# Kernel tuning notes

Measured on AMD Instinct MI355X. Metric: run time of the kernel, lower is better.

The kernel has to match this reference:

```python
"""Hybrid decoder layer with parallel head groups (Hymba-style integration).

Per layer (pre-RMSNorm, plain residual adds):
  1. mixing sub-layer: one combined input projection D_MODEL -> 4096 columns,
     partitioned into [diff-attn Q | diff-attn K | diff-attn V | pooling input].
     Head group A: causal differential attention (4 heads, NoPE).
     Head group B: causal multi-scale pooling mixer (4 channel groups, windows 2/4/8/16).
     Outputs concatenated over head groups -> one output projection.
  2. cross-attention sub-layer: 4 heads into 256 memory tokens.
  3. dense SwiGLU channel mixer.
Final RMSNorm.

Inputs:  x (BATCH, SEQ, D_MODEL) float32, mem (BATCH, 256, D_MODEL) float32, weights.
Output:  (BATCH, SEQ, D_MODEL).
"""
import math
import jax, jax.numpy as jnp
from jax import lax

D_MODEL = 2048
BATCH = 2
SEQ = 16384
DEPTH = 1

MEM_LEN = 256
D_ATTN = D_MODEL // 2
D_POOL = D_MODEL - D_ATTN
DIFF_HEAD_DIM = 128
N_DIFF_HEADS = D_ATTN // (2 * DIFF_HEAD_DIM)
D_IN = 3 * D_ATTN + D_POOL
POOL_WINDOWS = (2, 4, 8, 16)
N_POOL_GROUPS = len(POOL_WINDOWS)
POOL_GROUP_DIM = D_POOL // N_POOL_GROUPS
N_XATTN_HEADS = 4
XATTN_HEAD_DIM = D_MODEL // N_XATTN_HEADS
D_FF = -(-8 * D_MODEL // (3 * 256)) * 256
Q_BLOCK = 128
EPS = 1e-6
NEG_INF = -1e30


def _lambda_init(layer_idx):
    return 0.8 - 0.6 * math.exp(-0.3 * layer_idx)


def _rmsnorm(x, g):
    x32 = x.astype(jnp.float32)
    y = x32 * lax.rsqrt(jnp.mean(x32 * x32, axis=-1, keepdims=True) + EPS)
    return (y * g.astype(jnp.float32)).astype(x.dtype)


def _diff_attention(q, k, v, lam):
    """Causal differential attention, swept over 128-query blocks.
    q, k: (B, S, H, 2, d)  two query/key halves per head; v: (B, S, H, 2d); lam: scalar.
    Returns (B, S, H, 2d)."""
    B, S, H, _, d = q.shape
    nb = S // Q_BLOCK
    qh = q.transpose(0, 2, 3, 1, 4)
    kh = k.transpose(0, 2, 3, 1, 4)
    vh = v.transpose(0, 2, 1, 3)
    qb = qh.reshape(B, H, 2, nb, Q_BLOCK, d).transpose(3, 0, 1, 2, 4, 5)
    kpos = jnp.arange(S)
    scale = d ** -0.5

    def block(args):
        i, qi = args
        qpos = i * Q_BLOCK + jnp.arange(Q_BLOCK)
        s = jnp.einsum('bhmqd,bhmkd->bhmqk', qi, kh).astype(jnp.float32) * scale
        s = jnp.where(kpos[None, :] <= qpos[:, None], s, NEG_INF)
        p = jax.nn.softmax(s, axis=-1)
        wgt = p[:, :, 0] - lam * p[:, :, 1]
        return jnp.einsum('bhqk,bhkd->bhqd', wgt.astype(vh.dtype), vh)

    o = lax.map(block, (jnp.arange(nb), qb))
    return o.transpose(1, 0, 3, 2, 4).reshape(B, S, H, 2 * d)


def _multiscale_pool(u, w, scale):
    """Causal multi-scale pooling: channel group g takes the trailing mean over
    POOL_WINDOWS[g] positions (cumulative-sum form, fewer positions at the start)
    minus the token itself, then a per-group linear map and per-channel scale.
    u: (B, S, D_POOL); w: (G, Cg, Cg); scale: (D_POOL,)."""
    B, S, C = u.shape
    u32 = u.astype(jnp.float32)
    cs = jnp.concatenate([jnp.zeros((B, 1, C), jnp.float32), jnp.cumsum(u32, axis=1)], axis=1)
    csg = cs.reshape(B, S + 1, N_POOL_GROUPS, POOL_GROUP_DIM)
    ug = u32.reshape(B, S, N_POOL_GROUPS, POOL_GROUP_DIM)
    t = jnp.arange(S)
    outs = []
    for g, wl in enumerate(POOL_WINDOWS):
        upper = csg[:, 1:, g]
        lower = jnp.concatenate([jnp.zeros((B, wl - 1, POOL_GROUP_DIM), jnp.float32),
                                 csg[:, :S - wl + 1, g]], axis=1)
        cnt = jnp.minimum(t + 1, wl).astype(jnp.float32)[None, :, None]
        outs.append((upper - lower) / cnt - ug[:, :, g])
    pooled = jnp.stack(outs, axis=2).astype(u.dtype)
    mixed = jnp.einsum('bsgc,gcd->bsgd', pooled, w)
    return mixed.reshape(B, S, C) * scale


def _cross_attention(h, m, wq, wkv, wo):
    """Multi-head cross-attention from sequence h (B,S,D) into memory m (B,M,D)."""
    B, S, _ = h.shape
    M = m.shape[1]
    q = (h @ wq).reshape(B, S, N_XATTN_HEADS, XATTN_HEAD_DIM)
    kv = (m @ wkv).reshape(B, M, 2, N_XATTN_HEADS, XATTN_HEAD_DIM)
    k, v = kv[:, :, 0], kv[:, :, 1]
    s = jnp.einsum('bshd,bmhd->bhsm', q, k).astype(jnp.float32) * (XATTN_HEAD_DIM ** -0.5)
    p = jax.nn.softmax(s, axis=-1).astype(v.dtype)
    o = jnp.einsum('bhsm,bmhd->bshd', p, v).reshape(B, S, D_MODEL)
    return o @ wo


def _swiglu(h, w_gate, w_up, w_down):
    return (jax.nn.silu(h @ w_gate) * (h @ w_up)) @ w_down


def setup_inputs(seed: int = 0) -> dict:
    key = jax.random.key(seed)
    ks = jax.random.split(key, 24)

    def nrm(k, shape, s):
        return jax.random.normal(k, shape, jnp.float32) * s

    def gain(k, shape):
        return 1.0 + 0.02 * jax.random.normal(k, shape, jnp.float32)

    return {
        "x": nrm(ks[0], (BATCH, SEQ, D_MODEL), 1.0),
        "mem": nrm(ks[1], (BATCH, MEM_LEN, D_MODEL), 1.0),
        "norm_mix": gain(ks[2], (DEPTH, D_MODEL)),
        "w_in": nrm(ks[3], (DEPTH, D_MODEL, D_IN), D_MODEL ** -0.5),
        "lambda_q1": nrm(ks[4], (DEPTH, DIFF_HEAD_DIM), 0.1),
        "lambda_k1": nrm(ks[5], (DEPTH, DIFF_HEAD_DIM), 0.1),
        "lambda_q2": nrm(ks[6], (DEPTH, DIFF_HEAD_DIM), 0.1),
        "lambda_k2": nrm(ks[7], (DEPTH, DIFF_HEAD_DIM), 0.1),
        "subln": gain(ks[8], (DEPTH, 2 * DIFF_HEAD_DIM)),
        "pool_w": nrm(ks[9], (DEPTH, N_POOL_GROUPS, POOL_GROUP_DIM, POOL_GROUP_DIM), POOL_GROUP_DIM ** -0.5),
        "pool_scale": gain(ks[10], (DEPTH, D_POOL)),
        "w_o": nrm(ks[11], (DEPTH, D_MODEL, D_MODEL), D_MODEL ** -0.5),
        "norm_xattn": gain(ks[12], (DEPTH, D_MODEL)),
        "norm_mem": gain(ks[13], (DEPTH, D_MODEL)),
        "wq_x": nrm(ks[14], (DEPTH, D_MODEL, D_MODEL), D_MODEL ** -0.5),
        "wkv_x": nrm(ks[15], (DEPTH, D_MODEL, 2 * D_MODEL), D_MODEL ** -0.5),
        "wo_x": nrm(ks[16], (DEPTH, D_MODEL, D_MODEL), D_MODEL ** -0.5),
        "norm_ffn": gain(ks[17], (DEPTH, D_MODEL)),
        "w_gate": nrm(ks[18], (DEPTH, D_MODEL, D_FF), D_MODEL ** -0.5),
        "w_up": nrm(ks[19], (DEPTH, D_MODEL, D_FF), D_MODEL ** -0.5),
        "w_down": nrm(ks[20], (DEPTH, D_FF, D_MODEL), D_FF ** -0.5),
        "norm_final": gain(ks[21], (D_MODEL,)),
    }


def reference(x, mem, norm_mix, w_in, lambda_q1, lambda_k1, lambda_q2, lambda_k2,
              subln, pool_w, pool_scale, w_o, norm_xattn, norm_mem, wq_x, wkv_x,
              wo_x, norm_ffn, w_gate, w_up, w_down, norm_final):
    B, S, _ = x.shape
    for l in range(DEPTH):
        lam_init = _lambda_init(l)
        h = _rmsnorm(x, norm_mix[l])
        proj = h @ w_in[l]
        q = proj[..., :D_ATTN].reshape(B, S, N_DIFF_HEADS, 2, DIFF_HEAD_DIM)
        k = proj[..., D_ATTN:2 * D_ATTN].reshape(B, S, N_DIFF_HEADS, 2, DIFF_HEAD_DIM)
        v = proj[..., 2 * D_ATTN:3 * D_ATTN].reshape(B, S, N_DIFF_HEADS, 2 * DIFF_HEAD_DIM)
        u = proj[..., 3 * D_ATTN:]
        lam = (jnp.exp(jnp.sum(lambda_q1[l].astype(jnp.float32) * lambda_k1[l].astype(jnp.float32)))
               - jnp.exp(jnp.sum(lambda_q2[l].astype(jnp.float32) * lambda_k2[l].astype(jnp.float32)))
               + lam_init)
        o_attn = _diff_attention(q, k, v, lam)
        o_attn = (_rmsnorm(o_attn, subln[l]) * (1.0 - lam_init)).reshape(B, S, D_ATTN)
        o_pool = _multiscale_pool(u, pool_w[l], pool_scale[l])
        x = x + jnp.concatenate([o_attn, o_pool], axis=-1) @ w_o[l]
        hx = _rmsnorm(x, norm_xattn[l])
        m = _rmsnorm(mem, norm_mem[l])
        x = x + _cross_attention(hx, m, wq_x[l], wkv_x[l], wo_x[l])
        hf = _rmsnorm(x, norm_ffn[l])
        x = x + _swiglu(hf, w_gate[l], w_up[l], w_down[l])
    return _rmsnorm(x, norm_final)
```

## Files before the change

kernel.hip:

```cpp
#include <hip/hip_runtime.h>
#include <hip/hip_bf16.h>
#include <hip/hip_cooperative_groups.h>
#include <cstdio>
#include <cstdint>
namespace cg = cooperative_groups;

#ifndef PROBE_DUP
#define PROBE_DUP -1
#endif
#ifndef PROBE_SEAMS
#define PROBE_SEAMS 0
#endif
#ifndef MK_PER_PHASE
#define MK_PER_PHASE 0
#endif

constexpr int BATCH = 2, SEQ = 16384, DM = 2048, MEM = 256, DIN = 4096, DFF = 5632;
constexpr int M = BATCH * SEQ;
constexpr float EPS = 1e-6f;
constexpr float LAM_INIT = 0.2f;

namespace pg8 {
#define PG8_LAS __attribute__((address_space(3)))
typedef unsigned short bf16_t;
// ... 29 lines not shown
    __device__ bool next(int i, Unit& u) const {
        const long L = (long)i * G + c; if (L >= nwg) return false;
        int l = (int)L; u.pn = l % nN; l /= nN; u.pm = l % nM; u.z = l / nM; return true;
    }
};

__device__ __forceinline__ unsigned cvt_pk_bf16(float lo, float hi) { unsigned r; asm volatile("v_cvt_pk_bf16_f32 %0, %1, %2" : "=v"(r) : "v"(lo), "v"(hi)); return r; }

typedef f32x4 Acc[2][2][4][2];

struct EpiBf16 {
    static constexpr bool PERM = true;
    bf16_t* O; int ldc, ZH; long sOb, sOh; const float* cscale; int nsc;
    __device__ __forceinline__ void operator()(Acc& acc, const Unit& u, int wr, int wc, int fr, int fq, PG8_LAS unsigned char*) const {
        const int row0 = u.pm * BM + wr * 64 + fr, col0 = u.pn * BM + wc * 32 + 8 * fq;
        bf16_t* base = O + (size_t)(u.z / ZH) * sOb + (size_t)(u.z % ZH) * sOh;
        f32x4 sv[2][2];
#pragma unroll
        for (int bj = 0; bj < 2; ++bj)
#pragma unroll
            for (int n = 0; n < 2; ++n) sv[bj][n] = cscale ? *(const f32x4*)(cscale + (size_t)u.z * nsc + col0 + bj * HALF + 4 * n) : (f32x4){1.f, 1.f, 1.f, 1.f};
#pragma unroll
        for (int ai = 0; ai < 2; ++ai)
#pragma unroll
            for (int m = 0; m < 4; ++m) { bf16_t* rowp = base + (size_t)(row0 + ai * HALF + m * 16) * ldc + col0;
#pragma unroll
                for (int bj = 0; bj < 2; ++bj) { f32x4 v0 = acc[ai][bj][m][0] * sv[bj][0], v1 = acc[ai][bj][m][1] * sv[bj][1];
                    u32x4 w; w.x = cvt_pk_bf16(v0[0], v0[1]); w.y = cvt_pk_bf16(v0[2], v0[3]); w.z = cvt_pk_bf16(v1[0], v1[1]); w.w = cvt_pk_bf16(v1[2], v1[3]);
                    *(u32x4*)(rowp + bj * HALF) = w; } }
    }
};
template <bool BASE_BF16, bool OUT_BF16> struct EpiResX {
    static constexpr bool PERM = true;
    const void* base; void* out; int ldc;
    __device__ __forceinline__ void operator()(Acc& acc, const Unit& u, int wr, int wc, int fr, int fq, PG8_LAS unsigned char*) const {
        const int col0 = u.pn * BM + wc * 32 + 8 * fq;
#pragma unroll
        for (int ai = 0; ai < 2; ++ai)
#pragma unroll
            for (int m = 0; m < 4; ++m) { const int r = ai * HALF + wr * 64 + m * 16 + fr; const size_t off = (size_t)(u.pm * BM + r) * ldc + col0;
                f32x4 bs[2][2];
#pragma unroll
                for (int bj = 0; bj < 2; ++bj) {
                    if constexpr (BASE_BF16) { const u32x4 w = *(const u32x4*)((const bf16_t*)base + off + bj * HALF);
                        bs[bj][0] = (f32x4){__builtin_bit_cast(float, w.x << 16), __builtin_bit_cast(float, w.x & 0xffff0000u), __builtin_bit_cast(float, w.y << 16), __builtin_bit_cast(float, w.y & 0xffff0000u)};
                        bs[bj][1] = (f32x4){__builtin_bit_cast(float, w.z << 16), __builtin_bit_cast(float, w.z & 0xffff0000u), __builtin_bit_cast(float, w.w << 16), __builtin_bit_cast(float, w.w & 0xffff0000u)}; }
                    else { bs[bj][0] = *(const f32x4*)((const float*)base + off + bj * HALF); bs[bj][1] = *(const f32x4*)((const float*)base + off + bj * HALF + 4); } }
#pragma unroll
                for (int bj = 0; bj < 2; ++bj) { const f32x4 v0 = bs[bj][0] + acc[ai][bj][m][0], v1 = bs[bj][1] + acc[ai][bj][m][1];
                    if constexpr (OUT_BF16) { u32x4 w; w.x = cvt_pk_bf16(v0[0], v0[1]); w.y = cvt_pk_bf16(v0[2], v0[3]); w.z = cvt_pk_bf16(v1[0], v1[1]); w.w = cvt_pk_bf16(v1[2], v1[3]);
                        *(u32x4*)((bf16_t*)out + off + bj * HALF) = w; }
                    else { *(f32x4*)((float*)out + off + bj * HALF) = v0; *(f32x4*)((float*)out + off + bj * HALF + 4) = v1; } }
                asm volatile("" ::: "memory"); }
    }
};
struct EpiProj {
    static constexpr bool PERM = true;
    bf16_t* QKVH; bf16_t* U;
    __device__ __forceinline__ void operator()(Acc& acc, const Unit& u, int wr, int wc, int fr, int fq, PG8_LAS unsigned char*) const {
        const int row0 = u.pm * BM + wr * 64 + fr, b = (u.pm * BM) / SEQ, s0 = row0 - b * SEQ, cin = wc * 32 + 8 * fq;
#pragma unroll
        for (int ai = 0; ai < 2; ++ai)
#pragma unroll
            for (int m = 0; m < 4; ++m) {
#pragma unroll
                for (int bj = 0; bj < 2; ++bj) { const f32x4 v0 = acc[ai][bj][m][0], v1 = acc[ai][bj][m][1];
                    u32x4 w; w.x = cvt_pk_bf16(v0[0], v0[1]); w.y = cvt_pk_bf16(v0[2], v0[3]); w.z = cvt_pk_bf16(v1[0], v1[1]); w.w = cvt_pk_bf16(v1[2], v1[3]);
                    bf16_t* dst = (u.pn < 12) ? QKVH + ((size_t)(b * 24 + u.pn * 2 + bj) * SEQ + (s0 + ai * HALF + m * 16)) * 128 + cin
                                              : U + (size_t)(row0 + ai * HALF + m * 16) * 1024 + (u.pn - 12) * 256 + bj * HALF + cin;
                    *(u32x4*)dst = w; } }
    }
};
struct EpiResF32 {
    static constexpr bool PERM = false;
    const float* base; float* out; int ldc;
    __device__ __forceinline__ void operator()(Acc& acc, const Unit& u, int wr, int wc, int fr, int fq, PG8_LAS unsigned char*) const {
        const int col0 = u.pn * BM + wc * 32 + 4 * fq;
#pragma unroll
        for (int ai = 0; ai < 2; ++ai)
#pragma unroll
            for (int m = 0; m < 4; ++m) { const int r = ai * HALF + wr * 64 + m * 16 + fr; const size_t off = (size_t)(u.pm * BM + r) * ldc + col0;
                f32x4 bs[2][2];
#pragma unroll
                for (int bj = 0; bj < 2; ++bj)
#pragma unroll
                    for (int n = 0; n < 2; ++n) bs[bj][n] = *(const f32x4*)(base + off + bj * HALF + n * 16);
#pragma unroll
                for (int bj = 0; bj < 2; ++bj)
#pragma unroll
                    for (int n = 0; n < 2; ++n) *(f32x4*)(out + off + bj * HALF + n * 16) = bs[bj][n] + acc[ai][bj][m][n];
                asm volatile("" ::: "memory"); }
    }
};
struct EpiSwiGLU {
    static constexpr bool PERM = true;
    bf16_t* O; int ldc;
    __device__ __forceinline__ void operator()(Acc& acc, const Unit& u, int wr, int wc, int fr, int fq, PG8_LAS unsigned char*) const {
        const int row0 = u.pm * BM + wr * 64 + fr, col0 = u.pn * HALF + wc * 32 + 8 * fq;
#pragma unroll
        for (int ai = 0; ai < 2; ++ai)
#pragma unroll
            for (int m = 0; m < 4; ++m) { bf16_t* rowp = O + (size_t)(row0 + ai * HALF + m * 16) * ldc + col0;
                float h[8];
#pragma unroll
                for (int n = 0; n < 2; ++n)
#pragma unroll
                    for (int e = 0; e < 4; ++e) { const float gt = acc[ai][0][m][n][e], up = acc[ai][1][m][n][e];
                        const float sg = __builtin_amdgcn_rcpf(1.f + __builtin_amdgcn_exp2f(-1.4426950408889634f * gt));
                        h[n * 4 + e] = gt * sg * up; }
                u32x4 w; w.x = cvt_pk_bf16(h[0], h[1]); w.y = cvt_pk_bf16(h[2], h[3]); w.z = cvt_pk_bf16(h[4], h[5]); w.w = cvt_pk_bf16(h[6], h[7]);
                *(u32x4*)rowp = w; }
    }
};
struct EpiSoftmax {
    static constexpr bool PERM = true;
    bf16_t* O; long sOz; float sc2; int ldc;
    __device__ __forceinline__ void operator()(Acc& acc, const Unit& u, int wr, int wc, int fr, int fq, PG8_LAS unsigned char* xl) const {
        PG8_LAS float* MX = (PG8_LAS float*)xl;
        PG8_LAS float* SMv = (PG8_LAS float*)(xl + 4096);
#pragma unroll
        for (int ai = 0; ai < 2; ++ai)
#pragma unroll
            for (int m = 0; m < 4; ++m) { float mx = -3.0e38f;
#pragma unroll
                for (int bj = 0; bj < 2; ++bj)
#pragma unroll
                    for (int n = 0; n < 2; ++n) { f32x4 s = acc[ai][bj][m][n] * sc2; acc[ai][bj][m][n] = s; mx = fmaxf(mx, fmaxf(fmaxf(s[0], s[1]), fmaxf(s[2], s[3]))); }
                mx = fmaxf(mx, __shfl_xor(mx, 16)); mx = fmaxf(mx, __shfl_xor(mx, 32));
                if (fq == 0) MX[(ai * HALF + wr * 64 + m * 16 + fr) * 4 + wc] = mx; }
        asm volatile("s_waitcnt lgkmcnt(0)" ::: "memory"); __builtin_amdgcn_s_barrier(); asm volatile("" ::: "memory");
#pragma unroll
        for (int ai = 0; ai < 2; ++ai)
#pragma unroll
            for (int m = 0; m < 4; ++m) { const int r = ai * HALF + wr * 64 + m * 16 + fr;
                const f32x4 q = *(const PG8_LAS f32x4*)(MX + r * 4); const float rm = fmaxf(fmaxf(q[0], q[1]), fmaxf(q[2], q[3]));
                float sm = 0.f;
#pragma unroll
                for (int bj = 0; bj < 2; ++bj)
#pragma unroll
                    for (int n = 0; n < 2; ++n) { f32x4 s = acc[ai][bj][m][n];
#pragma unroll
                        for (int e = 0; e < 4; ++e) { s[e] = __builtin_amdgcn_exp2f(s[e] - rm); sm += s[e]; }
                        acc[ai][bj][m][n] = s; }
                sm += __shfl_xor(sm, 16); sm += __shfl_xor(sm, 32);
                if (fq == 0) SMv[r * 4 + wc] = sm; }
        asm volatile("s_waitcnt lgkmcnt(0)" ::: "memory"); __builtin_amdgcn_s_barrier(); asm volatile("" ::: "memory");
        const int row0 = u.pm * BM + wr * 64 + fr, col0 = wc * 32 + 8 * fq;
        bf16_t* base = O + (size_t)u.z * sOz;
#pragma unroll
        for (int ai = 0; ai < 2; ++ai)
#pragma unroll
            for (int m = 0; m < 4; ++m) { const int r = ai * HALF + wr * 64 + m * 16 + fr;
                const f32x4 q = *(const PG8_LAS f32x4*)(SMv + r * 4); const float inv = 1.0f / ((q[0] + q[1]) + (q[2] + q[3]));
                bf16_t* rowp = base + (size_t)(row0 + ai * HALF + m * 16) * ldc + u.pn * BM + col0;
#pragma unroll
                for (int bj = 0; bj < 2; ++bj) { const f32x4 v0 = acc[ai][bj][m][0] * inv, v1 = acc[ai][bj][m][1] * inv;
                    u32x4 w; w.x = cvt_pk_bf16(v0[0], v0[1]); w.y = cvt_pk_bf16(v0[2], v0[3]); w.z = cvt_pk_bf16(v1[0], v1[1]); w.w = cvt_pk_bf16(v1[2], v1[3]);
                    *(u32x4*)(rowp + bj * HALF) = w; } }
    }
};
// ... 483 lines not shown
}
__device__ __forceinline__ void attn_phase2(char* lds, const bf16* PROJ, bf16* O16, int G, int w, int wave) {
    for (int L = w; L < 1024; L += G)
        for (int pass = 0; pass < 2; ++pass) { const BlockRef2 cur = make_ref2(L, pass, PROJ, O16); block2(cur, lds, wave); }
}
#undef KSWZ2
#undef SBAR2
}

constexpr size_t MiB = 1u << 20;
constexpr size_t WS_WIN = 1 * MiB;
constexpr size_t WS_WO = 17 * MiB;
constexpr size_t WS_WQX = 25 * MiB;
constexpr size_t WS_WKV = 33 * MiB;
constexpr size_t WS_WOX = 49 * MiB;
constexpr size_t WS_WGU = 57 * MiB;
constexpr size_t WS_WDN = 101 * MiB;
constexpr size_t WS_WPOOL = 123 * MiB;
constexpr size_t WS_MN = 124 * MiB;
constexpr size_t WS_KX = 126 * MiB;
constexpr size_t WS_VXT = 128 * MiB;
constexpr size_t WS_HN = 144 * MiB;
constexpr size_t WS_PROJ = 272 * MiB;
constexpr size_t WS_O16 = 528 * MiB;
constexpr size_t WS_POOLED = 656 * MiB;
constexpr size_t WS_CONCAT = 720 * MiB;
constexpr size_t WS_QX = 272 * MiB;
constexpr size_t WS_PSC = 400 * MiB;
constexpr size_t WS_OX = 528 * MiB;
constexpr size_t WS_HID = 272 * MiB;
constexpr size_t WS_XB = 848 * MiB;
constexpr size_t WS_WQK = 130 * MiB;
constexpr size_t WS_WINU = 138 * MiB;
constexpr size_t WS_VWT = 976 * MiB;
constexpr size_t WS_END = 984 * MiB;

constexpr int LDS_BYTES = 147456;
constexpr int XL_OFF = 131072;
constexpr int NPHASE = 14;

typedef unsigned short bf16r;
typedef float f32x4 __attribute__((ext_vector_type(4)));
typedef unsigned v4u __attribute__((ext_vector_type(4)));
typedef unsigned v2u __attribute__((ext_vector_type(2)));
#define LAS __attribute__((address_space(3)))

__device__ __forceinline__ unsigned f2bf(float f) { unsigned u = __builtin_bit_cast(unsigned, f); return (u + 0x7fffu + ((u >> 16) & 1u)) >> 16; }
__device__ __forceinline__ unsigned pk2(float lo, float hi) { return f2bf(lo) | (f2bf(hi) << 16); }
__device__ __forceinline__ float bf2f(unsigned short b) { return __builtin_bit_cast(float, (unsigned)b << 16); }
__device__ __forceinline__ float wave_sum(float v) {
#pragma unroll
    for (int o = 1; o < 64; o <<= 1) v += __shfl_xor(v, o);
    return v;
}

__device__ __forceinline__ void transpose_item(const float* W, int N, bf16r* WT, int ldt, int k0, int n0, int drow0, LAS float* scr, int lane, const float* gn = nullptr) {
    const float gg = gn ? gn[n0 + (lane & 31)] : 1.f;
#pragma unroll 8
    for (int i = 0; i < 32; ++i) { const int kk = 2 * i + (lane >> 5); scr[kk * 33 + (lane & 31)] = W[(size_t)(k0 + kk) * N + n0 + (lane & 31)] * gg; }
    asm volatile("s_waitcnt lgkmcnt(0)" ::: "memory");
    const int c = lane & 7;
#pragma unroll
    for (int j = 0; j < 4; ++j) { const int n = (lane >> 3) + 8 * j; const LAS float* s = scr + (8 * c) * 33 + n;
        v4u o; o.x = pk2(s[0 * 33], s[1 * 33]); o.y = pk2(s[2 * 33], s[3 * 33]); o.z = pk2(s[4 * 33], s[5 * 33]); o.w = pk2(s[6 * 33], s[7 * 33]);
        *(v4u*)(WT + (size_t)(drow0 + n) * ldt + k0 + 8 * c) = o; }
    asm volatile("s_waitcnt lgkmcnt(0)" ::: "memory");
}
__device__ __forceinline__ void rms_row_bf16(const float* xrow, const float* g, bf16r* orow, int lane) {
    const f32x4* xr = (const f32x4*)xrow + lane; const f32x4* gr = (const f32x4*)g + lane;
    f32x4 v[8]; float s = 0.f;
#pragma unroll
    for (int j = 0; j < 8; ++j) { v[j] = xr[64 * j]; s += (v[j].x * v[j].x + v[j].y * v[j].y) + (v[j].z * v[j].z + v[j].w * v[j].w); }
    const float rstd = rsqrtf(wave_sum(s) * (1.f / DM) + EPS);
    v2u* o8 = (v2u*)orow + lane;
#pragma unroll
    for (int j = 0; j < 8; ++j) { const f32x4 gg = gr[64 * j]; v2u w; w.x = pk2(v[j].x * rstd * gg.x, v[j].y * rstd * gg.y); w.y = pk2(v[j].z * rstd * gg.z, v[j].w * rstd * gg.w); o8[64 * j] = w; }
}
__device__ __forceinline__ void rms_rowb_bf16(const bf16r* xrow, const float* g, bf16r* orow, int lane) {
    const v4u* xr = (const v4u*)xrow + lane; const f32x4* gr = (const f32x4*)g + 2 * lane;
    float v[4][8]; float s = 0.f;
#pragma unroll
    for (int j = 0; j < 4; ++j) { const v4u w = xr[64 * j];
#pragma unroll
        for (int e = 0; e < 4; ++e) { v[j][2 * e] = __builtin_bit_cast(float, w[e] << 16); v[j][2 * e + 1] = __builtin_bit_cast(float, w[e] & 0xffff0000u); }
#pragma unroll
        for (int e = 0; e < 8; ++e) s += v[j][e] * v[j][e]; }
    const float rstd = rsqrtf(wave_sum(s) * (1.f / DM) + EPS);
    v4u* o8 = (v4u*)orow + lane;
#pragma unroll
    for (int j = 0; j < 4; ++j) { const f32x4 g0 = gr[128 * j], g1 = gr[128 * j + 1]; v4u w;
        w.x = pk2(v[j][0] * rstd * g0.x, v[j][1] * rstd * g0.y); w.y = pk2(v[j][2] * rstd * g0.z, v[j][3] * rstd * g0.w);
        w.z = pk2(v[j][4] * rstd * g1.x, v[j][5] * rstd * g1.y); w.w = pk2(v[j][6] * rstd * g1.z, v[j][7] * rstd * g1.w); o8[64 * j] = w; }
// ... 46 lines not shown
#pragma unroll
    for (int r = 0; r < R; ++r) { float s = 0.f;
#pragma unroll
        for (int j = 0; j < 4; ++j)
#pragma unroll
            for (int e = 0; e < 4; ++e) { const float a = __builtin_bit_cast(float, w[r][j][e] << 16), b = __builtin_bit_cast(float, w[r][j][e] & 0xffff0000u); s += a * a + b * b; }
        ss[r] = s; }
#pragma unroll
    for (int o = 1; o < 64; o <<= 1) {
#pragma unroll
        for (int r = 0; r < R; ++r) ss[r] += __shfl_xor(ss[r], o); }
    const f32x4* gr = (const f32x4*)g + 2 * lane;
#pragma unroll
    for (int j = 0; j < 4; ++j) { const f32x4 g0 = gr[128 * j], g1 = gr[128 * j + 1];
#pragma unroll
        for (int r = 0; r < R; ++r) { const float rstd = rsqrtf(ss[r] * (1.f / DM) + EPS); float v[8];
#pragma unroll
            for (int e = 0; e < 4; ++e) { v[2 * e] = __builtin_bit_cast(float, w[r][j][e] << 16) * rstd; v[2 * e + 1] = __builtin_bit_cast(float, w[r][j][e] & 0xffff0000u) * rstd; }
            if constexpr (OUT_F32) { f32x4* o4 = (f32x4*)((float*)O + (size_t)(m0 + r) * DM) + 2 * lane;
                o4[128 * j] = (f32x4){v[0] * g0.x, v[1] * g0.y, v[2] * g0.z, v[3] * g0.w}; o4[128 * j + 1] = (f32x4){v[4] * g1.x, v[5] * g1.y, v[6] * g1.z, v[7] * g1.w}; }
            else { v4u q; q.x = pk2(v[0] * g0.x, v[1] * g0.y); q.y = pk2(v[2] * g0.z, v[3] * g0.w); q.z = pk2(v[4] * g1.x, v[5] * g1.y); q.w = pk2(v[6] * g1.z, v[7] * g1.w);
                ((v4u*)((bf16r*)O + (size_t)(m0 + r) * DM) + lane)[64 * j] = q; } } }
}
__device__ __forceinline__ void rms_row_f32_inplace(float* xrow, const float* g, int lane) {
    f32x4* xr = (f32x4*)xrow + lane; const f32x4* gr = (const f32x4*)g + lane;
    f32x4 v[8]; float s = 0.f;
#pragma unroll
    for (int j = 0; j < 8; ++j) { v[j] = xr[64 * j]; s += (v[j].x * v[j].x + v[j].y * v[j].y) + (v[j].z * v[j].z + v[j].w * v[j].w); }
    const float rstd = rsqrtf(wave_sum(s) * (1.f / DM) + EPS);
#pragma unroll
    for (int j = 0; j < 8; ++j) { const f32x4 gg = gr[64 * j]; xr[64 * j] = (f32x4){v[j].x * rstd * gg.x, v[j].y * rstd * gg.y, v[j].z * rstd * gg.z, v[j].w * rstd * gg.w}; }
}

struct Args { const float* in[22]; float* out; unsigned char* ws; int ph_lo, ph_hi; };
typedef const __attribute__((address_space(4))) unsigned long long* karg_t;
__device__ __forceinline__ unsigned long long ldarg(int i) { karg_t p = (karg_t)__builtin_amdgcn_kernarg_segment_ptr(); asm volatile("" : "+s"(p) :: "memory"); return p[i]; }
#define GASP __attribute__((address_space(1)))
#define AIN(i) ((const float*)(GASP const float*)ldarg(i))
#define AOUT() ((float*)(GASP float*)ldarg(22))
#define AWS() ((unsigned char*)(GASP unsigned char*)ldarg(23))
#define WSP(off) ((bf16r*)(AWS() + (off)))

__global__ void __launch_bounds__(512) fwd_kernel(Args a) {
    extern __shared__ __attribute__((aligned(16))) unsigned char lds[];
    LAS unsigned char* ldsl = (LAS unsigned char*)lds;
    const int wave = __builtin_amdgcn_readfirstlane((int)threadIdx.x >> 6);
#define lane ((int)__builtin_amdgcn_mbcnt_hi(~0u, __builtin_amdgcn_mbcnt_lo(~0u, 0u)))
#define tid (wave * 64 + lane)
    const int G = gridDim.x, bx = blockIdx.x;
    const int gw = bx * 8 + wave, NGW = G * 8;
    const int lo = a.ph_lo, hi = a.ph_hi; int nbar = 0;
#define IN(k) (lo <= (k) && (k) < hi)
#define CBAR() do { asm volatile("s_waitcnt vmcnt(0)" ::: "memory"); ++nbar; __syncthreads(); \
            if (tid == 0) { unsigned* ctr = (unsigned*)AWS(); \
                __builtin_amdgcn_fence(__ATOMIC_RELEASE, "agent"); asm volatile("s_waitcnt vmcnt(0)" ::: "memory"); \
                __hip_atomic_fetch_add(ctr, 1u, __ATOMIC_RELAXED, __HIP_MEMORY_SCOPE_AGENT); \
                const unsigned target = (unsigned)nbar * (unsigned)G; \
                while (__hip_atomic_load(ctr, __ATOMIC_RELAXED, __HIP_MEMORY_SCOPE_AGENT) < target) __builtin_amdgcn_s_sleep(2); \
                __builtin_amdgcn_fence(__ATOMIC_ACQUIRE, "agent"); asm volatile("s_waitcnt vmcnt(0)" ::: "memory"); } \
            __syncthreads(); } while (0)
#define SEAM(k) do { if (IN(k) && IN((k) + 1)) { if ((k) == 0) { asm volatile("s_waitcnt vmcnt(0)" ::: "memory"); cg::this_grid().sync(); } else { CBAR(); } } } while (0)

    if (lo == 0 && hi > 1 && bx == 0 && tid == 0) __hip_atomic_store((unsigned*)AWS(), 0u, __ATOMIC_RELAXED, __HIP_MEMORY_SCOPE_AGENT);
    if (IN(0)) {
        unsigned char* const ws_ = AWS(); bf16r* const WIN = (bf16r*)(ws_ + WS_WIN); bf16r* const WO = (bf16r*)(ws_ + WS_WO); bf16r* const WQX = (bf16r*)(ws_ + WS_WQX); bf16r* const WKV = (bf16r*)(ws_ + WS_WKV); bf16r* const WOX = (bf16r*)(ws_ + WS_WOX); bf16r* const WGU = (bf16r*)(ws_ + WS_WGU); bf16r* const WDN = (bf16r*)(ws_ + WS_WDN); bf16r* const WPOOL = (bf16r*)(ws_ + WS_WPOOL); bf16r* const MN = (bf16r*)(ws_ + WS_MN); bf16r* const HN = (bf16r*)(ws_ + WS_HN);

        LAS float* scr = (LAS float*)(ldsl + wave * 16384);
        constexpr int I_IN = 32 * 128, I_SQ = 32 * 64, I_KV = 32 * 128, I_G = 32 * 176, I_DN = 88 * 64, I_P = 4 * 4 * 8;
        constexpr int NITEMS = I_IN + 3 * I_SQ + I_KV + 2 * I_G + I_DN + I_P;
        for (int it = gw; it < NITEMS; it += NGW) {
            int r = it;
            if (r < I_IN) { const int kb = r / 128, nb = r % 128; if (nb < 96) transpose_item(AIN(3), DIN, WIN, DM, 64 * kb, 32 * nb, 32 * nb, scr, lane); continue; } r -= I_IN;
            if (r < I_SQ) { const int kb = r / 64, nb = r % 64; transpose_item(AIN(11), DM, WO, DM, 64 * kb, 32 * nb, 32 * nb, scr, lane); continue; } r -= I_SQ;
            if (r < I_SQ) { continue; } r -= I_SQ;
            if (r < I_KV) { const int kb = r / 128, nb = r % 128; transpose_item(AIN(15), 2 * DM, WKV, DM, 64 * kb, 32 * nb, 32 * nb, scr, lane); continue; } r -= I_KV;
            if (r < I_SQ) { const int kb = r / 64, nb = r % 64; transpose_item(AIN(16), DM, WOX, DM, 64 * kb, 32 * nb, 32 * nb, scr, lane); continue; } r -= I_SQ;
            if (r < I_G) { const int kb = r / 176, nb = r % 176, n0 = 32 * nb; transpose_item(AIN(18), DFF, WGU, DM, 64 * kb, n0, 256 * (n0 >> 7) + (n0 & 127), scr, lane); continue; } r -= I_G;
            if (r < I_G) { const int kb = r / 176, nb = r % 176, n0 = 32 * nb; transpose_item(AIN(19), DFF, WGU, DM, 64 * kb, n0, 256 * (n0 >> 7) + 128 + (n0 & 127), scr, lane); continue; } r -= I_G;
            if (r < I_DN) { const int kb = r / 64, nb = r % 64; transpose_item(AIN(20), DM, WDN, DFF, 64 * kb, 32 * nb, 32 * nb, scr, lane); continue; } r -= I_DN;
            { const int gidx = r / 32, q = r % 32, kb = q / 8, nb = q % 8; transpose_item(AIN(9) + (size_t)gidx * 65536, 256, WPOOL + (size_t)gidx * 65536, 256, 64 * kb, 32 * nb, 32 * nb, scr, lane, AIN(10) + gidx * 256); }
        }
        { const float* win = AIN(3); bf16r* winu = (bf16r*)(ws_ + WS_WINU);
          for (int i = bx * 512 + tid; i < DM * 1024 / 8; i += G * 512) { const int k = i >> 7, j8 = (i & 127) * 8; const f32x4* sp = (const f32x4*)(win + (size_t)k * DIN + 3072 + j8);
              const f32x4 a0 = sp[0], a1 = sp[1]; v4u w; w.x = pk2(a0.x, a0.y); w.y = pk2(a0.z, a0.w); w.z = pk2(a1.x, a1.y); w.w = pk2(a1.z, a1.w); *(v4u*)(winu + (size_t)k * 1024 + j8) = w; } }
        { const f32x4* src = (const f32x4*)AIN(14); v4u* dst = (v4u*)WQX;
          for (int i = bx * 512 + tid; i < DM * DM / 8; i += G * 512) { const f32x4 a0 = src[2 * i], a1 = src[2 * i + 1]; v4u w; w.x = pk2(a0.x, a0.y); w.y = pk2(a0.z, a0.w); w.z = pk2(a1.x, a1.y); w.w = pk2(a1.z, a1.w); dst[i] = w; } }
        { const float* xin = AIN(0); const float* gin = AIN(2); for (int m = gw * 4; m < M; m += NGW * 4) rms_rows_f32_to_bf16<4>(xin, gin, HN, m, lane); }
        for (int m = gw; m < BATCH * MEM; m += NGW) rms_row_bf16(AIN(1) + (size_t)m * DM, AIN(13), MN + (size_t)m * DM, lane);
        __syncthreads();
    }
    SEAM(0);
    if (IN(1)) {
        unsigned char* const ws_ = AWS(); bf16r* const HN = (bf16r*)(ws_ + WS_HN); bf16r* const WIN = (bf16r*)(ws_ + WS_WIN); bf16r* const PROJ = (bf16r*)(ws_ + WS_PROJ);

        {
            pg8::Gemm gf{(bf16r*)(ws_ + WS_WPOOL), (bf16r*)(ws_ + WS_WINU), 256, 1024, 256, 1, 65536, 0, 256, 0}; pg8::BatchOrder Sf; Sf.init(256, DM, 4, G, bx);
            pg8::EpiBf16 Ef{WIN + (size_t)3072 * DM, DM, 1, (long)256 * DM, 0, nullptr, 0};
            pg8::gemm_phase<pg8::EpiBf16, pg8::BatchOrder, true>(ldsl, ldsl + XL_OFF, gf, Sf, Ef);
            CBAR();
        }
        pg8::Gemm g{HN, WIN, DM, DM, DM, 1, 0, 0, 0, 0}; pg8::StaticOrder S; S.init(M, DIN, G, bx);
        pg8::EpiProj E{PROJ, PROJ + (size_t)192 * 1024 * 1024 / 2};
        pg8::gemm_phase<pg8::EpiProj, pg8::StaticOrder, true>(ldsl, ldsl + XL_OFF, g, S, E);
    }
    SEAM(1);
    if (IN(1) && IN(2)) { for (int ps_ = 0; ps_ < PROBE_SEAMS; ++ps_) CBAR(); }
    if (IN(2)) {
        unsigned char* const ws_ = AWS(); bf16r* const PROJ = (bf16r*)(ws_ + WS_PROJ); bf16r* const POOLED = (bf16r*)(ws_ + WS_POOLED); bf16r* const O16 = (bf16r*)(ws_ + WS_O16);

        {
            constexpr int RUN = 32;
            const int ntask = (M / RUN) * 128;
            for (int task = bx * 512 + tid; task < ntask; task += G * 512) {
                const int c8 = task & 127, token0 = (task >> 7) * RUN, t0 = token0 & (SEQ - 1);
                const int wl = 2 << (c8 >> 5);
                const bf16r* up = PROJ + (size_t)192 * 1024 * 1024 / 2 + (size_t)token0 * 1024 + c8 * 8;
                bf16r* op = (bf16r*)(ws_ + WS_CONCAT) + (size_t)token0 * DM + 1024 + c8 * 8;
                float sacc[8];
#pragma unroll
// ... 35 lines not shown
            const float s1 = wave_sum(lq1[lane] * lk1[lane] + lq1[lane + 64] * lk1[lane + 64]);
            const float s2 = wave_sum(lq2[lane] * lk2[lane] + lq2[lane + 64] * lk2[lane + 64]);
            const float lam = __expf(s1) - __expf(s2) + LAM_INIT;
            const f32x4 sg = *((const f32x4*)subln + lane);
            for (int m = gw; m < M; m += NGW) {
                const bf16r* orow = O16 + (size_t)m * 2048; bf16r* crow_ = CONCAT + (size_t)m * 2048;
#pragma unroll
                for (int h = 0; h < 4; ++h) {
                    const v2u w1 = *(const v2u*)(orow + h * 512 + 4 * lane), w2 = *(const v2u*)(orow + h * 512 + 256 + 4 * lane);
                    float d[4];
                    d[0] = __builtin_bit_cast(float, w1.x << 16) - lam * __builtin_bit_cast(float, w2.x << 16);
                    d[1] = __builtin_bit_cast(float, w1.x & 0xffff0000u) - lam * __builtin_bit_cast(float, w2.x & 0xffff0000u);
                    d[2] = __builtin_bit_cast(float, w1.y << 16) - lam * __builtin_bit_cast(float, w2.y << 16);
                    d[3] = __builtin_bit_cast(float, w1.y & 0xffff0000u) - lam * __builtin_bit_cast(float, w2.y & 0xffff0000u);
                    const float ss = wave_sum((d[0] * d[0] + d[1] * d[1]) + (d[2] * d[2] + d[3] * d[3]));
                    const float rstd = rsqrtf(ss * (1.f / 256.f) + EPS) * (1.0f - LAM_INIT);
                    v2u o; o.x = pk2(d[0] * rstd * sg.x, d[1] * rstd * sg.y); o.y = pk2(d[2] * rstd * sg.z, d[3] * rstd * sg.w);
                    *(v2u*)(crow_ + h * 256 + 4 * lane) = o;
                }
            }
        }
        __syncthreads();
        {
            pg8::Gemm g{MN, WKV, DM, DM, DM, 1, 0, 0, 0, 0}; pg8::StaticOrder S; S.init(BATCH * MEM, 2 * DM, G, bx);
            pg8::EpiBf16 E{KX, 2 * DM, 1, 0, 0, nullptr, 0};
            pg8::gemm_phase<pg8::EpiBf16, pg8::StaticOrder, true>(ldsl, ldsl + XL_OFF, g, S, E);
        }
    }
    SEAM(3);
    if (IN(4)) {
        unsigned char* const ws_ = AWS(); bf16r* const CONCAT = (bf16r*)(ws_ + WS_CONCAT); bf16r* const WO = (bf16r*)(ws_ + WS_WO); float* const xres = AOUT();

        pg8::Gemm g{CONCAT, WO, DM, DM, DM, 1, 0, 0, 0, 0}; pg8::StaticOrder S; S.init(M, DM, G, bx);
        pg8::EpiResX<false, true> E{AIN(0), ws_ + WS_XB, DM};
        pg8::gemm_phase<pg8::EpiResX<false, true>, pg8::StaticOrder, true>(ldsl, ldsl + XL_OFF, g, S, E);
    }
    SEAM(4);
    if (IN(5)) {
        unsigned char* const ws_ = AWS(); bf16r* const HN = (bf16r*)(ws_ + WS_HN); float* const xres = AOUT();
 { const float* gin = AIN(12); for (int m = gw * 4; m < M; m += NGW * 4) rms_rows_bf16<4, false>((const bf16r*)(ws_ + WS_XB), gin, HN, m, lane); }
        bf16r* const KV = (bf16r*)(ws_ + WS_KX); bf16r* const WQN = (bf16r*)(ws_ + WS_WQX); bf16r* const WOXt = (bf16r*)(ws_ + WS_WOX);
        __syncthreads();
        {   pg8::Gemm g{KV, WQN, 2 * DM, DM, 512, 4, (long)MEM * 2 * DM, 512, 0, 512}; pg8::BatchOrder S; S.init(MEM, DM, 8, G, bx);
            pg8::EpiBf16 E{(bf16r*)(ws_ + WS_WQK), DM, 4, (long)1024 * DM, (long)MEM * DM, nullptr, 0};
            pg8::gemm_phase<pg8::EpiBf16, pg8::BatchOrder, true>(ldsl, ldsl + XL_OFF, g, S, E); }
        {   pg8::Gemm g{WOXt, KV + 2048, DM, 2 * DM, 512, 4, 0, 512, (long)MEM * 2 * DM, 512}; pg8::BatchOrder S; S.init(DM, MEM, 8, G, G - 1 - bx);
            pg8::EpiBf16 E{(bf16r*)(ws_ + WS_VWT), 1024, 4, (long)DM * 1024, MEM, nullptr, 0};
            pg8::gemm_phase<pg8::EpiBf16, pg8::BatchOrder, true>(ldsl, ldsl + XL_OFF, g, S, E); }
    }
    SEAM(5);
    if (IN(6)) {
        unsigned char* const ws_ = AWS(); bf16r* const HN = (bf16r*)(ws_ + WS_HN); bf16r* const PSC = (bf16r*)(ws_ + WS_PSC);
        pg8::Gemm g{HN, (bf16r*)(ws_ + WS_WQK), DM, DM, DM, 1, 0, 0, (long)1024 * DM, 0}; pg8::StaticOrderZ S; S.init(M, 1024, G, bx); S.zdiv = SEQ / 256;
        pg8::EpiSoftmax E{PSC, 0, 0.044194173824159216f * 1.4426950408889634f, 1024};
        pg8::gemm_phase<pg8::EpiSoftmax, pg8::StaticOrderZ, true>(ldsl, ldsl + XL_OFF, g, S, E);
    }
    SEAM(6);
    if (IN(9)) {
        unsigned char* const ws_ = AWS(); bf16r* const PSC = (bf16r*)(ws_ + WS_PSC);
        pg8::Gemm g{PSC, (bf16r*)(ws_ + WS_VWT), 1024, 1024, 1024, 1, 0, 0, (long)DM * 1024, 0}; pg8::StaticOrderZ S; S.init(M, DM, G, bx); S.zdiv = SEQ / 256;
        pg8::EpiResX<true, true> E{ws_ + WS_XB, ws_ + WS_XB, DM};
        pg8::gemm_phase<pg8::EpiResX<true, true>, pg8::StaticOrderZ, true>(ldsl, ldsl + XL_OFF, g, S, E);
    }
    SEAM(9);
    if (IN(10)) {
        unsigned char* const ws_ = AWS(); bf16r* const HN = (bf16r*)(ws_ + WS_HN); float* const xres = AOUT();
 { const float* gin = AIN(17); for (int m = gw * 4; m < M; m += NGW * 4) rms_rows_bf16<4, false>((const bf16r*)(ws_ + WS_XB), gin, HN, m, lane); } }
    SEAM(10);
    if (IN(11)) {
        unsigned char* const ws_ = AWS(); bf16r* const HN = (bf16r*)(ws_ + WS_HN); bf16r* const WGU = (bf16r*)(ws_ + WS_WGU); bf16r* const HID = (bf16r*)(ws_ + WS_HID);

        pg8::Gemm g{HN, WGU, DM, DM, DM, 1, 0, 0, 0, 0}; pg8::StaticOrder S; S.init(M, 2 * DFF, G, bx);
        pg8::EpiSwiGLU E{HID, DFF};
        pg8::gemm_phase<pg8::EpiSwiGLU, pg8::StaticOrder, true>(ldsl, ldsl + XL_OFF, g, S, E);
    }
    SEAM(11);
    if (IN(12)) {
        unsigned char* const ws_ = AWS(); bf16r* const HID = (bf16r*)(ws_ + WS_HID); bf16r* const WDN = (bf16r*)(ws_ + WS_WDN); float* const xres = AOUT();

        pg8::Gemm g{HID, WDN, DFF, DFF, DFF, 1, 0, 0, 0, 0}; pg8::StaticOrder S; S.init(M, DM, G, bx);
        pg8::EpiResX<true, true> E{ws_ + WS_XB, ws_ + WS_XB, DM};
        pg8::gemm_phase<pg8::EpiResX<true, true>, pg8::StaticOrder, true>(ldsl, ldsl + XL_OFF, g, S, E);
    }
    SEAM(12);
    if (IN(13)) {
        unsigned char* const ws_ = AWS(); float* const xres = AOUT();
 { const float* gin = AIN(21); for (int m = gw * 4; m < M; m += NGW * 4) rms_rows_bf16<4, true>((const bf16r*)(ws_ + WS_XB), gin, xres, m, lane); } }
#undef IN
#undef SEAM
#undef lane
#undef tid
}

extern "C" void kernel_launch(void* const* d_in, const int* in_sizes, int n_in, void* d_out, int out_size, void* d_ws, size_t ws_size, hipStream_t stream) {
    static int grid = 0;
    if (grid == 0) {
        if (n_in != 22 || in_sizes[0] != M * DM || out_size != M * DM || ws_size < WS_END) {
            fprintf(stderr, "kernel_launch: unexpected shapes n_in %d in0 %d out %d ws %zu (need %zu)\n", n_in, n_in > 0 ? in_sizes[0] : -1, out_size, ws_size, (size_t)WS_END); grid = -1; return; }
        int dev = 0, cus = 0, per_cu = 0;
        (void)hipGetDevice(&dev); (void)hipDeviceGetAttribute(&cus, hipDeviceAttributeMultiprocessorCount, dev);
        if (hipFuncSetAttribute((const void*)fwd_kernel, hipFuncAttributeMaxDynamicSharedMemorySize, LDS_BYTES) != hipSuccess) { fprintf(stderr, "kernel_launch: hipFuncSetAttribute failed\n"); grid = -1; return; }
        if (hipOccupancyMaxActiveBlocksPerMultiprocessor(&per_cu, (const void*)fwd_kernel, 512, LDS_BYTES) != hipSuccess || per_cu < 1) { fprintf(stderr, "kernel_launch: occupancy query gave %d\n", per_cu); per_cu = 1; }
        (void)hipGetLastError();
        if (cus <= 0) cus = 256;
        grid = cus * per_cu;
        if (grid > 256) grid = 256;
    }
    if (grid < 0) return;
    Args a{};
    for (int i = 0; i < 22; ++i) a.in[i] = (const float*)d_in[i];
    a.out = (float*)d_out; a.ws = (unsigned char*)d_ws;
#if MK_PER_PHASE
    for (int p = 0; p < NPHASE; ++p) { a.ph_lo = p; a.ph_hi = p + 1; hipLaunchKernelGGL(fwd_kernel, dim3(grid), dim3(512), LDS_BYTES, stream, a); }
#else
// ... 12 lines not shown
```

Baseline: 5.503 ms.

## Fold RMSNorm into GEMM epilogues via partial sum-of-squares and weight-folded gains

The residual-add epilogues now also write per-row partial sums of squares. The following GEMMs read the un-normalized bf16 residual directly and apply rsqrt row scales, loaded into LDS, inside their softmax and SwiGLU epilogues. The norm gains are folded into the transposed cross-attn Q and gate/up weights at preprocessing. This removes the two standalone RMSNorm passes over the full activation and one grid barrier, at the cost of extra epilogue reductions and shuffles, a small workspace buffer, and a possible precision change from multiplying the unnormalized bf16 input.

```diff
diff --git a/kernel.hip b/kernel.hip
--- a/kernel.hip
+++ b/kernel.hip
@@ -85,13 +85,14 @@
 };
 template <bool BASE_BF16, bool OUT_BF16> struct EpiResX {
     static constexpr bool PERM = true;
-    const void* base; void* out; int ldc;
+    const void* base; void* out; int ldc; float* ssp;
     __device__ __forceinline__ void operator()(Acc& acc, const Unit& u, int wr, int wc, int fr, int fq, PG8_LAS unsigned char*) const {
         const int col0 = u.pn * BM + wc * 32 + 8 * fq;
 #pragma unroll
         for (int ai = 0; ai < 2; ++ai)
 #pragma unroll
             for (int m = 0; m < 4; ++m) { const int r = ai * HALF + wr * 64 + m * 16 + fr; const size_t off = (size_t)(u.pm * BM + r) * ldc + col0;
+                float q_ = 0.f;
                 f32x4 bs[2][2];
 #pragma unroll
                 for (int bj = 0; bj < 2; ++bj) {
@@ -101,9 +102,11 @@
                     else { bs[bj][0] = *(const f32x4*)((const float*)base + off + bj * HALF); bs[bj][1] = *(const f32x4*)((const float*)base + off + bj * HALF + 4); } }
 #pragma unroll
                 for (int bj = 0; bj < 2; ++bj) { const f32x4 v0 = bs[bj][0] + acc[ai][bj][m][0], v1 = bs[bj][1] + acc[ai][bj][m][1];
+                    q_ += ((v0[0] * v0[0] + v0[1] * v0[1]) + (v0[2] * v0[2] + v0[3] * v0[3])) + ((v1[0] * v1[0] + v1[1] * v1[1]) + (v1[2] * v1[2] + v1[3] * v1[3]));
                     if constexpr (OUT_BF16) { u32x4 w; w.x = cvt_pk_bf16(v0[0], v0[1]); w.y = cvt_pk_bf16(v0[2], v0[3]); w.z = cvt_pk_bf16(v1[0], v1[1]); w.w = cvt_pk_bf16(v1[2], v1[3]);
                         *(u32x4*)((bf16_t*)out + off + bj * HALF) = w; }
                     else { *(f32x4*)((float*)out + off + bj * HALF) = v0; *(f32x4*)((float*)out + off + bj * HALF + 4) = v1; } }
+                if (ssp) { q_ += __shfl_xor(q_, 16); q_ += __shfl_xor(q_, 32); if (fq == 0) ssp[(size_t)(u.pm * BM + r) * 32 + u.pn * 4 + wc] = q_; }
                 asm volatile("" ::: "memory"); }
     }
 };
@@ -147,9 +150,10 @@
 };
 struct EpiSwiGLU {
     static constexpr bool PERM = true;
-    bf16_t* O; int ldc;
-    __device__ __forceinline__ void operator()(Acc& acc, const Unit& u, int wr, int wc, int fr, int fq, PG8_LAS unsigned char*) const {
+    bf16_t* O; int ldc; int pm0;
+    __device__ __forceinline__ void operator()(Acc& acc, const Unit& u, int wr, int wc, int fr, int fq, PG8_LAS unsigned char* xl) const {
         const int row0 = u.pm * BM + wr * 64 + fr, col0 = u.pn * HALF + wc * 32 + 8 * fq;
+        const PG8_LAS float* T_ = (const PG8_LAS float*)(xl + 8192) + ((u.pm - pm0) >> 3) * 256 + wr * 64 + fr;
 #pragma unroll
         for (int ai = 0; ai < 2; ++ai)
 #pragma unroll
@@ -158,7 +162,7 @@
 #pragma unroll
                 for (int n = 0; n < 2; ++n)
 #pragma unroll
-                    for (int e = 0; e < 4; ++e) { const float gt = acc[ai][0][m][n][e], up = acc[ai][1][m][n][e];
+                    for (int e = 0; e < 4; ++e) { const float rs_ = T_[ai * HALF + m * 16]; const float gt = acc[ai][0][m][n][e] * rs_, up = acc[ai][1][m][n][e] * rs_;
                         const float sg = __builtin_amdgcn_rcpf(1.f + __builtin_amdgcn_exp2f(-1.4426950408889634f * gt));
                         h[n * 4 + e] = gt * sg * up; }
                 u32x4 w; w.x = cvt_pk_bf16(h[0], h[1]); w.y = cvt_pk_bf16(h[2], h[3]); w.z = cvt_pk_bf16(h[4], h[5]); w.w = cvt_pk_bf16(h[6], h[7]);
@@ -167,7 +171,7 @@
 };
 struct EpiSoftmax {
     static constexpr bool PERM = true;
-    bf16_t* O; long sOz; float sc2; int ldc;
+    bf16_t* O; long sOz; float sc2; int ldc; int pm0;
     __device__ __forceinline__ void operator()(Acc& acc, const Unit& u, int wr, int wc, int fr, int fq, PG8_LAS unsigned char* xl) const {
         PG8_LAS float* MX = (PG8_LAS float*)xl;
         PG8_LAS float* SMv = (PG8_LAS float*)(xl + 4096);
@@ -178,7 +182,7 @@
 #pragma unroll
                 for (int bj = 0; bj < 2; ++bj)
 #pragma unroll
-                    for (int n = 0; n < 2; ++n) { f32x4 s = acc[ai][bj][m][n] * sc2; acc[ai][bj][m][n] = s; mx = fmaxf(mx, fmaxf(fmaxf(s[0], s[1]), fmaxf(s[2], s[3]))); }
+                    for (int n = 0; n < 2; ++n) { f32x4 s = acc[ai][bj][m][n] * (sc2 * ((const PG8_LAS float*)(xl + 8192))[((u.pm - pm0) >> 3) * 256 + ai * HALF + wr * 64 + m * 16 + fr]); acc[ai][bj][m][n] = s; mx = fmaxf(mx, fmaxf(fmaxf(s[0], s[1]), fmaxf(s[2], s[3]))); }
                 mx = fmaxf(mx, __shfl_xor(mx, 16)); mx = fmaxf(mx, __shfl_xor(mx, 32));
                 if (fq == 0) MX[(ai * HALF + wr * 64 + m * 16 + fr) * 4 + wc] = mx; }
         asm volatile("s_waitcnt lgkmcnt(0)" ::: "memory"); __builtin_amdgcn_s_barrier(); asm volatile("" ::: "memory");
@@ -728,6 +732,7 @@
 constexpr size_t WS_XB = 848 * MiB;
 constexpr size_t WS_WQK = 130 * MiB;
 constexpr size_t WS_WINU = 138 * MiB;
+constexpr size_t WS_SSP = 656 * MiB;
 constexpr size_t WS_VWT = 976 * MiB;
 constexpr size_t WS_END = 984 * MiB;
 
@@ -750,10 +755,10 @@
     return v;
 }
 
-__device__ __forceinline__ void transpose_item(const float* W, int N, bf16r* WT, int ldt, int k0, int n0, int drow0, LAS float* scr, int lane, const float* gn = nullptr) {
+__device__ __forceinline__ void transpose_item(const float* W, int N, bf16r* WT, int ldt, int k0, int n0, int drow0, LAS float* scr, int lane, const float* gn = nullptr, const float* gk = nullptr) {
     const float gg = gn ? gn[n0 + (lane & 31)] : 1.f;
 #pragma unroll 8
-    for (int i = 0; i < 32; ++i) { const int kk = 2 * i + (lane >> 5); scr[kk * 33 + (lane & 31)] = W[(size_t)(k0 + kk) * N + n0 + (lane & 31)] * gg; }
+    for (int i = 0; i < 32; ++i) { const int kk = 2 * i + (lane >> 5); const float g2 = gk ? gk[k0 + kk] : 1.f; scr[kk * 33 + (lane & 31)] = W[(size_t)(k0 + kk) * N + n0 + (lane & 31)] * (gg * g2); }
     asm volatile("s_waitcnt lgkmcnt(0)" ::: "memory");
     const int c = lane & 7;
 #pragma unroll
@@ -866,6 +871,15 @@
     for (int j = 0; j < 8; ++j) { const f32x4 gg = gr[64 * j]; xr[64 * j] = (f32x4){v[j].x * rstd * gg.x, v[j].y * rstd * gg.y, v[j].z * rstd * gg.z, v[j].w * rstd * gg.w}; }
 }
 
+__device__ __forceinline__ void load_row_scales(LAS unsigned char* xl, const float* ssp, int pm0, int nM, int t) {
+    LAS float* T = (LAS float*)(xl + 8192);
+    for (int i = t; i < 1024; i += 512) { const int pm = pm0 + 8 * (i >> 8); float sum = 0.f;
+        if (pm < nM) { const f32x4* q = (const f32x4*)(ssp + (size_t)(pm * 256 + (i & 255)) * 32);
+#pragma unroll
+            for (int j = 0; j < 8; ++j) { const f32x4 v = q[j]; sum += (v.x + v.y) + (v.z + v.w); } }
+        T[i] = rsqrtf(sum * (1.f / DM) + EPS); }
+    __syncthreads();
+}
 struct Args { const float* in[22]; float* out; unsigned char* ws; int ph_lo, ph_hi; };
 typedef const __attribute__((address_space(4))) unsigned long long* karg_t;
 __device__ __forceinline__ unsigned long long ldarg(int i) { karg_t p = (karg_t)__builtin_amdgcn_kernarg_segment_ptr(); asm volatile("" : "+s"(p) :: "memory"); return p[i]; }
@@ -909,8 +923,8 @@
             if (r < I_SQ) { continue; } r -= I_SQ;
             if (r < I_KV) { const int kb = r / 128, nb = r % 128; transpose_item(AIN(15), 2 * DM, WKV, DM, 64 * kb, 32 * nb, 32 * nb, scr, lane); continue; } r -= I_KV;
             if (r < I_SQ) { const int kb = r / 64, nb = r % 64; transpose_item(AIN(16), DM, WOX, DM, 64 * kb, 32 * nb, 32 * nb, scr, lane); continue; } r -= I_SQ;
-            if (r < I_G) { const int kb = r / 176, nb = r % 176, n0 = 32 * nb; transpose_item(AIN(18), DFF, WGU, DM, 64 * kb, n0, 256 * (n0 >> 7) + (n0 & 127), scr, lane); continue; } r -= I_G;
-            if (r < I_G) { const int kb = r / 176, nb = r % 176, n0 = 32 * nb; transpose_item(AIN(19), DFF, WGU, DM, 64 * kb, n0, 256 * (n0 >> 7) + 128 + (n0 & 127), scr, lane); continue; } r -= I_G;
+            if (r < I_G) { const int kb = r / 176, nb = r % 176, n0 = 32 * nb; transpose_item(AIN(18), DFF, WGU, DM, 64 * kb, n0, 256 * (n0 >> 7) + (n0 & 127), scr, lane, nullptr, AIN(17)); continue; } r -= I_G;
+            if (r < I_G) { const int kb = r / 176, nb = r % 176, n0 = 32 * nb; transpose_item(AIN(19), DFF, WGU, DM, 64 * kb, n0, 256 * (n0 >> 7) + 128 + (n0 & 127), scr, lane, nullptr, AIN(17)); continue; } r -= I_G;
             if (r < I_DN) { const int kb = r / 64, nb = r % 64; transpose_item(AIN(20), DM, WDN, DFF, 64 * kb, 32 * nb, 32 * nb, scr, lane); continue; } r -= I_DN;
             { const int gidx = r / 32, q = r % 32, kb = q / 8, nb = q % 8; transpose_item(AIN(9) + (size_t)gidx * 65536, 256, WPOOL + (size_t)gidx * 65536, 256, 64 * kb, 32 * nb, 32 * nb, scr, lane, AIN(10) + gidx * 256); }
         }
@@ -918,7 +932,8 @@
           for (int i = bx * 512 + tid; i < DM * 1024 / 8; i += G * 512) { const int k = i >> 7, j8 = (i & 127) * 8; const f32x4* sp = (const f32x4*)(win + (size_t)k * DIN + 3072 + j8);
               const f32x4 a0 = sp[0], a1 = sp[1]; v4u w; w.x = pk2(a0.x, a0.y); w.y = pk2(a0.z, a0.w); w.z = pk2(a1.x, a1.y); w.w = pk2(a1.z, a1.w); *(v4u*)(winu + (size_t)k * 1024 + j8) = w; } }
         { const f32x4* src = (const f32x4*)AIN(14); v4u* dst = (v4u*)WQX;
-          for (int i = bx * 512 + tid; i < DM * DM / 8; i += G * 512) { const f32x4 a0 = src[2 * i], a1 = src[2 * i + 1]; v4u w; w.x = pk2(a0.x, a0.y); w.y = pk2(a0.z, a0.w); w.z = pk2(a1.x, a1.y); w.w = pk2(a1.z, a1.w); dst[i] = w; } }
+          const float* gxa = AIN(12);
+          for (int i = bx * 512 + tid; i < DM * DM / 8; i += G * 512) { const float gk_ = gxa[i >> 8]; const f32x4 a0 = src[2 * i] * gk_, a1 = src[2 * i + 1] * gk_; v4u w; w.x = pk2(a0.x, a0.y); w.y = pk2(a0.z, a0.w); w.z = pk2(a1.x, a1.y); w.w = pk2(a1.z, a1.w); dst[i] = w; } }
         { const float* xin = AIN(0); const float* gin = AIN(2); for (int m = gw * 4; m < M; m += NGW * 4) rms_rows_f32_to_bf16<4>(xin, gin, HN, m, lane); }
         for (int m = gw; m < BATCH * MEM; m += NGW) rms_row_bf16(AIN(1) + (size_t)m * DM, AIN(13), MN + (size_t)m * DM, lane);
         __syncthreads();
@@ -1020,13 +1035,12 @@
         unsigned char* const ws_ = AWS(); bf16r* const CONCAT = (bf16r*)(ws_ + WS_CONCAT); bf16r* const WO = (bf16r*)(ws_ + WS_WO); float* const xres = AOUT();
 
         pg8::Gemm g{CONCAT, WO, DM, DM, DM, 1, 0, 0, 0, 0}; pg8::StaticOrder S; S.init(M, DM, G, bx);
-        pg8::EpiResX<false, true> E{AIN(0), ws_ + WS_XB, DM};
+        pg8::EpiResX<false, true> E{AIN(0), ws_ + WS_XB, DM, (float*)(ws_ + WS_SSP)};
         pg8::gemm_phase<pg8::EpiResX<false, true>, pg8::StaticOrder, true>(ldsl, ldsl + XL_OFF, g, S, E);
     }
     SEAM(4);
     if (IN(5)) {
         unsigned char* const ws_ = AWS(); bf16r* const HN = (bf16r*)(ws_ + WS_HN); float* const xres = AOUT();
- { const float* gin = AIN(12); for (int m = gw * 4; m < M; m += NGW * 4) rms_rows_bf16<4, false>((const bf16r*)(ws_ + WS_XB), gin, HN, m, lane); }
         bf16r* const KV = (bf16r*)(ws_ + WS_KX); bf16r* const WQN = (bf16r*)(ws_ + WS_WQX); bf16r* const WOXt = (bf16r*)(ws_ + WS_WOX);
         __syncthreads();
         {   pg8::Gemm g{KV, WQN, 2 * DM, DM, 512, 4, (long)MEM * 2 * DM, 512, 0, 512}; pg8::BatchOrder S; S.init(MEM, DM, 8, G, bx);
@@ -1039,27 +1053,27 @@
     SEAM(5);
     if (IN(6)) {
         unsigned char* const ws_ = AWS(); bf16r* const HN = (bf16r*)(ws_ + WS_HN); bf16r* const PSC = (bf16r*)(ws_ + WS_PSC);
-        pg8::Gemm g{HN, (bf16r*)(ws_ + WS_WQK), DM, DM, DM, 1, 0, 0, (long)1024 * DM, 0}; pg8::StaticOrderZ S; S.init(M, 1024, G, bx); S.zdiv = SEQ / 256;
-        pg8::EpiSoftmax E{PSC, 0, 0.044194173824159216f * 1.4426950408889634f, 1024};
+        pg8::Gemm g{(const bf16r*)(ws_ + WS_XB), (bf16r*)(ws_ + WS_WQK), DM, DM, DM, 1, 0, 0, (long)1024 * DM, 0}; pg8::StaticOrderZ S; S.init(M, 1024, G, bx); S.zdiv = SEQ / 256;
+        pg8::Unit u0; const int pm0 = S.next(0, u0) ? u0.pm : 0;
+        load_row_scales(ldsl + XL_OFF, (const float*)(ws_ + WS_SSP), pm0, M / 256, tid);
+        pg8::EpiSoftmax E{PSC, 0, 0.044194173824159216f * 1.4426950408889634f, 1024, pm0};
         pg8::gemm_phase<pg8::EpiSoftmax, pg8::StaticOrderZ, true>(ldsl, ldsl + XL_OFF, g, S, E);
     }
     SEAM(6);
     if (IN(9)) {
         unsigned char* const ws_ = AWS(); bf16r* const PSC = (bf16r*)(ws_ + WS_PSC);
         pg8::Gemm g{PSC, (bf16r*)(ws_ + WS_VWT), 1024, 1024, 1024, 1, 0, 0, (long)DM * 1024, 0}; pg8::StaticOrderZ S; S.init(M, DM, G, bx); S.zdiv = SEQ / 256;
-        pg8::EpiResX<true, true> E{ws_ + WS_XB, ws_ + WS_XB, DM};
+        pg8::EpiResX<true, true> E{ws_ + WS_XB, ws_ + WS_XB, DM, (float*)(ws_ + WS_SSP) + (size_t)M * 32};
         pg8::gemm_phase<pg8::EpiResX<true, true>, pg8::StaticOrderZ, true>(ldsl, ldsl + XL_OFF, g, S, E);
     }
     SEAM(9);
-    if (IN(10)) {
-        unsigned char* const ws_ = AWS(); bf16r* const HN = (bf16r*)(ws_ + WS_HN); float* const xres = AOUT();
- { const float* gin = AIN(17); for (int m = gw * 4; m < M; m += NGW * 4) rms_rows_bf16<4, false>((const bf16r*)(ws_ + WS_XB), gin, HN, m, lane); } }
-    SEAM(10);
     if (IN(11)) {
         unsigned char* const ws_ = AWS(); bf16r* const HN = (bf16r*)(ws_ + WS_HN); bf16r* const WGU = (bf16r*)(ws_ + WS_WGU); bf16r* const HID = (bf16r*)(ws_ + WS_HID);
 
-        pg8::Gemm g{HN, WGU, DM, DM, DM, 1, 0, 0, 0, 0}; pg8::StaticOrder S; S.init(M, 2 * DFF, G, bx);
-        pg8::EpiSwiGLU E{HID, DFF};
+        pg8::Gemm g{(const bf16r*)(ws_ + WS_XB), WGU, DM, DM, DM, 1, 0, 0, 0, 0}; pg8::StaticOrder S; S.init(M, 2 * DFF, G, bx);
+        pg8::Unit u0; const int pm0 = S.next(0, u0) ? u0.pm : 0;
+        load_row_scales(ldsl + XL_OFF, (const float*)(ws_ + WS_SSP) + (size_t)M * 32, pm0, M / 256, tid);
+        pg8::EpiSwiGLU E{HID, DFF, pm0};
         pg8::gemm_phase<pg8::EpiSwiGLU, pg8::StaticOrder, true>(ldsl, ldsl + XL_OFF, g, S, E);
     }
     SEAM(11);
@@ -1067,7 +1081,7 @@
         unsigned char* const ws_ = AWS(); bf16r* const HID = (bf16r*)(ws_ + WS_HID); bf16r* const WDN = (bf16r*)(ws_ + WS_WDN); float* const xres = AOUT();
 
         pg8::Gemm g{HID, WDN, DFF, DFF, DFF, 1, 0, 0, 0, 0}; pg8::StaticOrder S; S.init(M, DM, G, bx);
-        pg8::EpiResX<true, true> E{ws_ + WS_XB, ws_ + WS_XB, DM};
+        pg8::EpiResX<true, true> E{ws_ + WS_XB, ws_ + WS_XB, DM, nullptr};
         pg8::gemm_phase<pg8::EpiResX<true, true>, pg8::StaticOrder, true>(ldsl, ldsl + XL_OFF, g, S, E);
     }
     SEAM(12);
```

Result: no change. 5.481 ms, median of 2 (-0.4%).
